# Performance work log

Measured on AMD Instinct MI355X. Metric: run time of the kernel, lower is better.

## Reference

```python
"""Hybrid bidirectional encoder trunk: DEPTH layers, each = adaLN-modulated sandwich-normed parallel-head-group mixer
(multi-head latent attention group + chunked spatial-gating MLP group, concatenated into one output projection),
followed by an adaLN-modulated sandwich-normed SwiGLU FFN. The same parameters are applied to two request groups.

Inputs:  x_prompt (BATCH, SEQ, D_MODEL), x_sample (DEC_BATCH, DEC_SEQ, D_MODEL),
         c_prompt (BATCH, D_MODEL), c_sample (DEC_BATCH, D_MODEL), per-layer weights stacked on a leading DEPTH axis.
Outputs: (y_prompt (BATCH, SEQ, D_MODEL), y_sample (DEC_BATCH, DEC_SEQ, D_MODEL)).
"""
import math
import jax, jax.numpy as jnp
from jax import lax

D_MODEL = 1024
BATCH = 2
SEQ = 8192
DEPTH = 2
DEC_BATCH = 8
DEC_SEQ = 2048

D_MIX = D_MODEL
D_A = D_MIX // 2
D_B = D_MIX - D_A
N_HEADS_A = 8
QK_NOPE = 64
QK_ROPE = 32
V_DIM = D_A // N_HEADS_A
Q_LORA = 384
KV_LORA = 256
ROPE_THETA = 10000.0
Q_BLOCK = 128
CHUNK = 128
G_B = 8
C_B = D_B // G_B
D_FF = ((8 * D_MODEL // 3 + 255) // 256) * 256
EPS = 1e-6
IN_COLS = Q_LORA + KV_LORA + QK_ROPE + 2 * D_B
IN_SPLITS = [Q_LORA, Q_LORA + KV_LORA, Q_LORA + KV_LORA + QK_ROPE, Q_LORA + KV_LORA + QK_ROPE + D_B]
N_MOD = 6


def _rmsnorm(x, g):
    xf = x.astype(jnp.float32)
    y = xf * lax.rsqrt(jnp.mean(xf * xf, axis=-1, keepdims=True) + EPS)
    return (y * g.astype(jnp.float32)).astype(x.dtype)


def _rope(x, cos, sin):
    half = x.shape[-1] // 2
    x1, x2 = x[..., :half], x[..., half:]
    cos = cos.astype(x.dtype)
    sin = sin.astype(x.dtype)
    return jnp.concatenate([x1 * cos - x2 * sin, x1 * sin + x2 * cos], axis=-1)


def _mla_attention(q_nope, q_rope, k_nope, k_rope, val):
    B, S, H, _ = q_nope.shape
    nb = S // Q_BLOCK
    scale = 1.0 / math.sqrt(QK_NOPE + QK_ROPE)
    qn = q_nope.reshape(B, nb, Q_BLOCK, H, QK_NOPE).transpose(1, 0, 2, 3, 4)
    qr = q_rope.reshape(B, nb, Q_BLOCK, H, QK_ROPE).transpose(1, 0, 2, 3, 4)

    def block(args):
        qn_b, qr_b = args
        s = (jnp.einsum('bqhd,bkhd->bhqk', qn_b, k_nope)
             + jnp.einsum('bqhd,bkd->bhqk', qr_b, k_rope))
        p = jax.nn.softmax(s.astype(jnp.float32) * scale, axis=-1)
        return jnp.einsum('bhqk,bkhd->bqhd', p.astype(val.dtype), val)

    out = lax.map(block, (qn, qr))
    return out.transpose(1, 0, 2, 3, 4).reshape(B, S, H * V_DIM)


def _spatial_gating(u, v, w_s, b_s):
    B, S, _ = v.shape
    n = S // CHUNK
    vr = v.reshape(B, n, CHUNK, G_B, C_B)
    mixed = jnp.einsum('gts,bnsgc->bntgc', w_s, vr) + b_s.T[None, None, :, :, None].astype(v.dtype)
    return u * mixed.reshape(B, S, D_B)


def _mixer(h, w_in, g_q_a, w_q_b, g_kv_a, w_kv_b, g_sgu, w_spatial, b_spatial, g_out_a, g_out_b, w_out):
    B, S, _ = h.shape
    z = h @ w_in
    q_a, kv_a, k_r, u, v = jnp.split(z, IN_SPLITS, axis=-1)
    q = (_rmsnorm(q_a, g_q_a) @ w_q_b).reshape(B, S, N_HEADS_A, QK_NOPE + QK_ROPE)
    q_nope, q_rope = q[..., :QK_NOPE], q[..., QK_NOPE:]
    kv = (_rmsnorm(kv_a, g_kv_a) @ w_kv_b).reshape(B, S, N_HEADS_A, QK_NOPE + V_DIM)
    k_nope, val = kv[..., :QK_NOPE], kv[..., QK_NOPE:]
    pos = jnp.arange(S, dtype=jnp.float32)
    inv_freq = ROPE_THETA ** (-jnp.arange(0, QK_ROPE, 2, dtype=jnp.float32) / QK_ROPE)
    ang = pos[:, None] * inv_freq[None, :]
    cos, sin = jnp.cos(ang), jnp.sin(ang)
    q_rope = _rope(q_rope, cos[:, None, :], sin[:, None, :])
    k_rope = _rope(k_r, cos, sin)
    attn = _mla_attention(q_nope, q_rope, k_nope, k_rope, val)
    sgu = _spatial_gating(jax.nn.gelu(u), _rmsnorm(jax.nn.gelu(v), g_sgu), w_spatial, b_spatial)
    merged = jnp.concatenate([_rmsnorm(attn, g_out_a), _rmsnorm(sgu, g_out_b)], axis=-1)
    return merged @ w_out


def _trunk(x, c, params):
    (w_mod, b_mod, g_pre_mix, g_post_mix, g_pre_ffn, g_post_ffn, w_in, g_q_a, w_q_b, g_kv_a, w_kv_b,
     g_sgu, w_spatial, b_spatial, g_out_a, g_out_b, w_out, w_gate, w_up, w_down) = params
    cs = jax.nn.silu(c)
    for l in range(DEPTH):
        mod = (cs @ w_mod[l] + b_mod[l])[:, None, :]
        sh1, sc1, ga1, sh2, sc2, ga2 = jnp.split(mod, N_MOD, axis=-1)
        h = _rmsnorm(x, g_pre_mix[l]) * (1 + sc1) + sh1
        m = _mixer(h, w_in[l], g_q_a[l], w_q_b[l], g_kv_a[l], w_kv_b[l], g_sgu[l], w_spatial[l], b_spatial[l],
                   g_out_a[l], g_out_b[l], w_out[l])
        x = x + ga1 * _rmsnorm(m, g_post_mix[l])
        h = _rmsnorm(x, g_pre_ffn[l]) * (1 + sc2) + sh2
        f = (jax.nn.silu(h @ w_gate[l]) * (h @ w_up[l])) @ w_down[l]
        x = x + ga2 * _rmsnorm(f, g_post_ffn[l])
    return x


def setup_inputs(seed: int = 0) -> dict:
    key = jax.random.key(seed)
    ks = jax.random.split(key, 32)
    f32 = jnp.float32

    def nrm(k, shape, scale):
        return jax.random.normal(k, shape, f32) * scale

    def gain(k, shape):
        return 1.0 + 0.02 * jax.random.normal(k, shape, f32)

    L = DEPTH
    return {
        'x_prompt': nrm(ks[0], (BATCH, SEQ, D_MODEL), 1.0),
        'x_sample': nrm(ks[1], (DEC_BATCH, DEC_SEQ, D_MODEL), 1.0),
        'c_prompt': nrm(ks[2], (BATCH, D_MODEL), 1.0),
        'c_sample': nrm(ks[3], (DEC_BATCH, D_MODEL), 1.0),
        'w_mod': nrm(ks[4], (L, D_MODEL, N_MOD * D_MODEL), 0.5 * D_MODEL ** -0.5),
        'b_mod': nrm(ks[5], (L, N_MOD * D_MODEL), 0.01),
        'g_pre_mix': gain(ks[6], (L, D_MODEL)),
        'g_post_mix': gain(ks[7], (L, D_MODEL)),
        'g_pre_ffn': gain(ks[8], (L, D_MODEL)),
        'g_post_ffn': gain(ks[9], (L, D_MODEL)),
        'w_in': nrm(ks[10], (L, D_MODEL, IN_COLS), D_MODEL ** -0.5),
        'g_q_a': gain(ks[11], (L, Q_LORA)),
        'w_q_b': nrm(ks[12], (L, Q_LORA, N_HEADS_A * (QK_NOPE + QK_ROPE)), Q_LORA ** -0.5),
        'g_kv_a': gain(ks[13], (L, KV_LORA)),
        'w_kv_b': nrm(ks[14], (L, KV_LORA, N_HEADS_A * (QK_NOPE + V_DIM)), KV_LORA ** -0.5),
        'g_sgu': gain(ks[15], (L, D_B)),
        'w_spatial': nrm(ks[16], (L, G_B, CHUNK, CHUNK), CHUNK ** -0.5),
        'b_spatial': 1.0 + nrm(ks[17], (L, G_B, CHUNK), 0.01),
        'g_out_a': gain(ks[18], (L, D_A)),
        'g_out_b': gain(ks[19], (L, D_B)),
        'w_out': nrm(ks[20], (L, D_MIX, D_MODEL), D_MIX ** -0.5),
        'w_gate': nrm(ks[21], (L, D_MODEL, D_FF), D_MODEL ** -0.5),
        'w_up': nrm(ks[22], (L, D_MODEL, D_FF), D_MODEL ** -0.5),
        'w_down': nrm(ks[23], (L, D_FF, D_MODEL), D_FF ** -0.5),
    }


def reference(x_prompt, x_sample, c_prompt, c_sample, w_mod, b_mod, g_pre_mix, g_post_mix, g_pre_ffn, g_post_ffn,
              w_in, g_q_a, w_q_b, g_kv_a, w_kv_b, g_sgu, w_spatial, b_spatial, g_out_a, g_out_b, w_out,
              w_gate, w_up, w_down):
    params = (w_mod, b_mod, g_pre_mix, g_post_mix, g_pre_ffn, g_post_ffn, w_in, g_q_a, w_q_b, g_kv_a, w_kv_b,
              g_sgu, w_spatial, b_spatial, g_out_a, g_out_b, w_out, w_gate, w_up, w_down)
    y_prompt = _trunk(x_prompt, c_prompt, params)
    y_sample = _trunk(x_sample, c_sample, params)
    return (y_prompt, y_sample)
```

## Files before the change

kernel.hip:

```cpp
#include <hip/hip_runtime.h>
#include <hip/hip_cooperative_groups.h>
#include <cstdio>
#include <cstdint>
namespace cg = cooperative_groups;
namespace pg8 {
#define PG8_LAS __attribute__((address_space(3)))
typedef unsigned short bf16_t;
typedef short bf16x8 __attribute__((ext_vector_type(8)));
typedef float f32x4 __attribute__((ext_vector_type(4)));
typedef unsigned u32x4 __attribute__((ext_vector_type(4)));
constexpr int BM = 256, BK = 64, HALF = 128, HTB = HALF * BK * 2  , STAGE_BYTES = 8 * HTB, NXCD = 8, WGM = 8;

__host__ __device__ __forceinline__ int lds_byte(int r, int c) { const int st = (r >> 4) * 2 + (c >> 5), rr = r & 15, cc = c & 31, ob = rr * 64 + cc * 2; return st * 1024 + (ob ^ (((ob >> 9) & 1) << 5)); }
__host__ __device__ __forceinline__ void stage_rc(int b, int& R, int& C) { const int st = b / 1024, sb = b % 1024, swz = sb ^ (((sb >> 9) & 1) << 5); R = (st >> 1) * 16 + swz / 64; C = (st & 1) * 32 + (swz % 64) / 2; }
__host__ __device__ __forceinline__ int perm32(int rho) { const int n = rho >> 4, i = rho & 15; return 8 * (i >> 2) + 4 * n + (i & 3); }

struct Unit { int pm, pn; };
struct Gemm { const bf16_t* A; const bf16_t* Bt; int M, N, K, lda; };

struct StaticOrder {
    int nM, nN, nwg, G, c;
    __host__ __device__ void init(int M, int N, int G_, int c_) { nM = M / BM; nN = N / BM; nwg = nM * nN; G = G_; c = c_; }
    __host__ __device__ bool next(int i, Unit& u) const {
        const long L = (long)i * G + c; if (L >= nwg) return false;
// ... 90 lines not shown
            PG8_STAGE(PG8_SB(0, 1), b2 + hstepB, voffB);
            PG8_WAIT_V(6); PG8_BAR; PG8_MMA(1, 1, At, B1); PG8_BAR;
            PG8_LDB(B0, 1, 0); PG8_SCHED; PG8_LDA(At, 1, 0); PG8_STAGE(PG8_SA(0, 1), a2 + hstepA, voffA);
            PG8_WAIT_L(8); PG8_BAR; PG8_WAIT_L(0); PG8_MMA(0, 0, At, B0); PG8_BAR; PG8_SCHED;
            PG8_LDB(B1, 1, 1); PG8_STAGE(PG8_SB(1, 0), b3, voffB);
            PG8_BAR; PG8_WAIT_L(0); PG8_MMA(0, 1, At, B1); PG8_BAR;
            PG8_LDA(At, 1, 1); PG8_STAGE(PG8_SA(1, 0), a3, voffA);
            PG8_BAR; PG8_WAIT_L(0); PG8_MMA(1, 0, At, B0); PG8_BAR; PG8_SCHED;
            PG8_STAGE(PG8_SB(1, 1), b3 + hstepB, voffB);
            PG8_WAIT_V(6); PG8_BAR; PG8_MMA(1, 1, At, B1); PG8_BAR;
            }
        }
        if constexpr (ALIGN_EPI) { if (wr == 0) PG8_BAR; }
        if constexpr (!Epi::AFTER_DRAIN) { E(acc, cur, wr, wc, fr, fq); S.done(cur); }
        if (!has_next) break;
#pragma unroll
        for (int a = 0; a < 2; ++a)
#pragma unroll
            for (int b = 0; b < 2; ++b)
#pragma unroll
                for (int m = 0; m < 4; ++m)
#pragma unroll
                    for (int n = 0; n < 2; ++n) acc[a][b][m][n] = (f32x4){0.f, 0.f, 0.f, 0.f};
        cur = nxt; cA = nA; cB = nB; ++ui;
        if constexpr (ALIGN_EPI) { if (wr == 1) PG8_BAR; }
    }
    PG8_WAIT_V(0);
    if constexpr (!ALIGN_EPI) { if (wr == 0) PG8_BAR; }
    PG8_BAR;
    if constexpr (Epi::AFTER_DRAIN) { E.fused(acc, cur, wr, wc, fr, fq, lds, wid, lane); S.done(cur); }
#undef PG8_SA
#undef PG8_SB
#undef PG8_STAGE
#undef PG8_LDA
#undef PG8_LDB
#undef PG8_MMA
#undef PG8_WAIT_V
#undef PG8_WAIT_L
#undef PG8_BAR
#undef PG8_SCHED
}
}

#define LAS __attribute__((address_space(3)))
using pg8::bf16_t; using pg8::bf16x8; using pg8::f32x4; using pg8::u32x4;
typedef float f32x16 __attribute__((ext_vector_type(16)));
typedef float f32x2v __attribute__((ext_vector_type(2)));
typedef __bf16 bf16x2v __attribute__((ext_vector_type(2)));
typedef unsigned u32x2 __attribute__((ext_vector_type(2)));

constexpr int T = 32768, TP = 16384, DM = 1024, NLAYER = 2, NCR = 10, NMODC = 6144;
constexpr int INC = 1696, LZ = 1728, ZQ = 0, ZKV = 384, ZKR = 640, ZU = 704, ZV = 1216, ZATT = 192, NIN = 1792;
constexpr int DFF = 2816, NGU = 5632;
constexpr float EPS = 1e-6f;
constexpr float QSCALE = 0.10206207261596577f * 1.4426950408889634f;
constexpr size_t MiB = 1u << 20;
constexpr size_t WS_MOD = 512 * 1024, WS_ROPE = 1 * MiB, WS_SSQ = 2 * MiB, WS_W = 3 * MiB;
constexpr size_t OW_IN = 0, OW_QB = 3670016, OW_KVB = 4259840, OW_OUT = 4784128, OW_GU = 6881280, OW_D = 18415616, OW_S = 24182784, WL = 24444928;
constexpr size_t WS_H = 50 * MiB, WS_Z = 114 * MiB, WS_VT = 222 * MiB, WS_END = 254 * MiB;
static_assert(WS_Z + (size_t)32768 * LZ * 2 <= WS_VT, "z fits");
static_assert(WS_W + 2 * WL <= WS_H, "weights fit");
constexpr int LDS_BYTES = 147456;

struct Args { const float* in[24]; float* out; unsigned char* ws; };
constexpr int TAB_OFF = LDS_BYTES - 256;
typedef const float* cfptr;
#define GAS __attribute__((address_space(1)))
#define EB(xo) ((bf16_t*)((unsigned char*)(xo) + 2048))
#define INP(k) ((const float*)(ws + ((LAS long long*)(lds + TAB_OFF))[k]))

__device__ __forceinline__ float bf_lo(unsigned w) { return __uint_as_float(w << 16); }
__device__ __forceinline__ float bf_hi(unsigned w) { return __uint_as_float(w & 0xffff0000u); }
__device__ __forceinline__ unsigned pk2(float lo, float hi) { f32x2v v = {lo, hi}; bf16x2v b = __builtin_convertvector(v, bf16x2v); return __builtin_bit_cast(unsigned, b); }
__device__ __forceinline__ float wave_sum(float v) {
#pragma unroll
    for (int o = 1; o < 64; o <<= 1) v += __shfl_xor(v, o);
    return v;
}
__device__ __forceinline__ float gelu_tanh(float x) {
    const float u = 0.7978845608028654f * (x + 0.044715f * x * x * x);
    const float e = __builtin_amdgcn_exp2f(-2.8853900817779268f * u);
    return x * __builtin_amdgcn_rcpf(1.0f + e);
}
__device__ __forceinline__ float silu_f(float x) { return x * __builtin_amdgcn_rcpf(1.0f + __builtin_amdgcn_exp2f(-1.4426950408889634f * x)); }
__device__ __forceinline__ int tok_pos(int row) { return row < TP ? (row & 8191) : (row & 2047); }
__device__ __forceinline__ int tok_cr(int row) { return row < TP ? (row >> 13) : 2 + ((row - TP) >> 11); }

namespace pg8 {
template <bool MK> struct EpiStore {
    static constexpr bool PERM = true, AFTER_DRAIN = false, MIDK = MK;
    bf16_t* O; int ldc; int ncols; const float* ssq;
    __device__ __forceinline__ void operator()(const f32x4 (&acc)[2][2][4][2], const Unit& u, int wr, int wc, int fr, int fq) const {
        const int row0 = u.pm * BM + wr * 64 + fr, col0 = u.pn * BM + wc * 32 + 8 * fq;
#pragma unroll
        for (int ai = 0; ai < 2; ++ai)
#pragma unroll
            for (int m = 0; m < 4; ++m) { bf16_t* rowp = O + (size_t)(row0 + ai * HALF + m * 16) * ldc + col0;
#pragma unroll
                for (int bj = 0; bj < 2; ++bj) if (col0 + bj * HALF < ncols) { const f32x4 v0 = acc[ai][bj][m][0], v1 = acc[ai][bj][m][1];
                    u32x4 w; w.x = pk2(v0[0], v0[1]); w.y = pk2(v0[2], v0[3]); w.z = pk2(v1[0], v1[1]); w.w = pk2(v1[2], v1[3]);
                    *(u32x4*)(rowp + bj * HALF) = w; } }
    }
    __device__ __forceinline__ void midk(f32x4 (&acc)[2][2][4][2], const Unit& u, int wr, int fr) const {
#pragma unroll
        for (int ai = 0; ai < 2; ++ai)
#pragma unroll
            for (int m = 0; m < 4; ++m) { int row = u.pm * BM + ai * HALF + wr * 64 + m * 16 + fr; asm volatile("" : "+v"(row) :: "memory"); const f32x4* p = (const f32x4*)(ssq + (size_t)row * 8);
                const f32x4 s0 = p[0], s1 = p[1]; const float s = ((s0[0] + s0[1]) + (s0[2] + s0[3])) + ((s1[0] + s1[1]) + (s1[2] + s1[3]));
                const float rs = rsqrtf(s * (1.0f / 512.0f) + EPS);
#pragma unroll
                for (int bj = 0; bj < 2; ++bj)
#pragma unroll
                    for (int n = 0; n < 2; ++n) acc[ai][bj][m][n] *= rs; }
    }
};
struct EpiQ {
    static constexpr bool PERM = false, AFTER_DRAIN = false, MIDK = false;
    bf16_t* Q; const float* rope; const float* rstd;
    __device__ __forceinline__ void midk(f32x4 (&)[2][2][4][2], const Unit&, int, int) const {}
    __device__ __forceinline__ void operator()(const f32x4 (&acc)[2][2][4][2], const Unit& u, int wr, int wc, int fr, int fq) const {
        const int G0 = 8 * u.pn + wc, part0 = G0 % 3, part1 = (G0 + 4) % 3;
#pragma unroll
        for (int ai = 0; ai < 2; ++ai)
#pragma unroll
            for (int m = 0; m < 4; ++m) { int row = u.pm * BM + ai * HALF + wr * 64 + m * 16 + fr; asm volatile("" : "+v"(row)); bf16_t* rp = Q + (size_t)row * 768 + 32 * G0 + 4 * fq;
                const float rs = rstd[row] * QSCALE;
                f32x4 cs = {1.f, 1.f, 1.f, 1.f}, sn = {0.f, 0.f, 0.f, 0.f};
                if (part0 == 2 || part1 == 2) { const f32x4* t = (const f32x4*)(rope + ((size_t)tok_pos(row) * 16 + 4 * fq) * 2); const f32x4 c0 = t[0], c1 = t[1];
                    cs = (f32x4){c0[0], c0[2], c1[0], c1[2]}; sn = (f32x4){c0[1], c0[3], c1[1], c1[3]}; }
#pragma unroll
                for (int bj = 0; bj < 2; ++bj) { const bool rp2 = (bj == 0 ? part0 : part1) == 2;
                    f32x4 x1 = acc[ai][bj][m][0] * rs, x2 = acc[ai][bj][m][1] * rs;
                    if (rp2) { const f32x4 o1 = x1 * cs - x2 * sn, o2 = x1 * sn + x2 * cs; x1 = o1; x2 = o2; }
                    u32x2 w1, w2; w1.x = pk2(x1[0], x1[1]); w1.y = pk2(x1[2], x1[3]); w2.x = pk2(x2[0], x2[1]); w2.y = pk2(x2[2], x2[3]);
                    *(u32x2*)(rp + 128 * bj) = w1; *(u32x2*)(rp + 128 * bj + 16) = w2; }
                asm volatile("" ::: "memory"); }
    }
};
struct EpiKV {
    static constexpr bool PERM = true, AFTER_DRAIN = false, MIDK = false;
    bf16_t* kn; bf16_t* vt; const float* rstd;
    __device__ __forceinline__ void midk(f32x4 (&)[2][2][4][2], const Unit&, int, int) const {}
    __device__ __forceinline__ void operator()(const f32x4 (&acc)[2][2][4][2], const Unit& u, int wr, int wc, int fr, int fq) const {
        const int sfr = (fr & 3) | ((fr & 4) << 1) | ((fr & 8) >> 1); const int within = 32 * wc + 8 * fq;
#pragma unroll
        for (int ai = 0; ai < 2; ++ai)
#pragma unroll
            for (int m = 0; m < 4; ++m) { int row = u.pm * BM + ai * HALF + wr * 64 + m * 16 + fr; asm volatile("" : "+v"(row)); const float rs = rstd[row];
#pragma unroll
                for (int bj = 0; bj < 2; ++bj) { const int head = 2 * u.pn + bj;
                    const f32x4 v0 = acc[ai][bj][m][0] * rs, v1 = acc[ai][bj][m][1] * rs;
                    u32x4 w; w.x = pk2(v0[0], v0[1]); w.y = pk2(v0[2], v0[3]); w.z = pk2(v1[0], v1[1]); w.w = pk2(v1[2], v1[3]);
                    if (wc < 2) { *(u32x4*)(kn + (size_t)row * LZ + head * 64 + within) = w; }
                    else {
                        const int q = fr & 3;
#define SELW(i) ((i) == 0 ? w.x : (i) == 1 ? w.y : (i) == 2 ? w.z : w.w)
                        const unsigned own = SELW(q), s1 = SELW(q ^ 1), s2 = SELW(q ^ 2), s3 = SELW(q ^ 3);
#undef SELW
                        const unsigned r1 = (unsigned)__builtin_amdgcn_update_dpp(0, (int)s1, 0xB1, 0xf, 0xf, false);
                        const unsigned r2 = (unsigned)__builtin_amdgcn_update_dpp(0, (int)s2, 0x4E, 0xf, 0xf, false);
                        const unsigned r3 = (unsigned)__builtin_amdgcn_update_dpp(0, (int)s3, 0x1B, 0xf, 0xf, false);
#define TOK(j) ((j) == q ? own : (j) == (q ^ 1) ? r1 : (j) == (q ^ 2) ? r2 : r3)
                        const unsigned t0 = TOK(0), t1 = TOK(1), t2 = TOK(2), t3 = TOK(3);
#undef TOK
                        u32x2 lo, hi2; lo.x = __builtin_amdgcn_perm(t1, t0, 0x05040100u); lo.y = __builtin_amdgcn_perm(t3, t2, 0x05040100u);
                        hi2.x = __builtin_amdgcn_perm(t1, t0, 0x07060302u); hi2.y = __builtin_amdgcn_perm(t3, t2, 0x07060302u);
                        bf16_t* vp = vt + (size_t)(head * 64 + within - 64 + 2 * q) * T + ((row & ~15) | (sfr & ~3));
                        *(u32x2*)vp = lo; *(u32x2*)(vp + (size_t)T) = hi2; } }
                asm volatile("" ::: "memory"); }
    }
};
struct EpiGU {
    static constexpr bool PERM = true, AFTER_DRAIN = false, MIDK = false;
    bf16_t* O;
    __device__ __forceinline__ void midk(f32x4 (&)[2][2][4][2], const Unit&, int, int) const {}
    __device__ __forceinline__ void operator()(const f32x4 (&acc)[2][2][4][2], const Unit& u, int wr, int wc, int fr, int fq) const {
        const int col = 128 * u.pn + 32 * wc + 8 * fq;
#pragma unroll
        for (int ai = 0; ai < 2; ++ai)
#pragma unroll
            for (int m = 0; m < 4; ++m) { const int row = u.pm * BM + ai * HALF + wr * 64 + m * 16 + fr;
                const f32x4 g0 = acc[ai][0][m][0], g1 = acc[ai][0][m][1], u0 = acc[ai][1][m][0], u1 = acc[ai][1][m][1];
                u32x4 w; w.x = pk2(silu_f(g0[0]) * u0[0], silu_f(g0[1]) * u0[1]); w.y = pk2(silu_f(g0[2]) * u0[2], silu_f(g0[3]) * u0[3]);
                w.z = pk2(silu_f(g1[0]) * u1[0], silu_f(g1[1]) * u1[1]); w.w = pk2(silu_f(g1[2]) * u1[2], silu_f(g1[3]) * u1[3]);
                *(u32x4*)(O + (size_t)row * DFF + col) = w; }
    }
};
}

__device__ __forceinline__ int rowmap(int mode, int n) { return mode == 0 ? n : mode == 3 ? (n < 672 ? n : n + 32) : (((n >> 7) << 8) + (n & 127) + (mode == 2 ? 128 : 0)); }
__device__ __forceinline__ void transpose_item(const float* W, int K, int N, bf16_t* WT, int mode, const float* gain, LAS float* scr, int item, int lane) {
    const int nblk = N / 32, kb = item / nblk, nb = item % nblk, k0 = 64 * kb, n0 = 32 * nb;
    { const int kq = lane >> 3, nq = lane & 7;
      f32x4 v[8];
#pragma unroll
      for (int i = 0; i < 8; ++i) v[i] = *(const f32x4*)(W + (size_t)(k0 + 8 * i + kq) * N + n0 + 4 * nq);
#pragma unroll
      for (int i = 0; i < 8; ++i) { const int kk = 8 * i + kq; const float gk = gain ? gain[k0 + kk] : 1.0f;
#pragma unroll
          for (int e = 0; e < 4; ++e) scr[kk * 33 + 4 * nq + e] = v[i][e] * gk; } }
    asm volatile("s_waitcnt lgkmcnt(0)" ::: "memory");
    const int c = lane & 7;
#pragma unroll
    for (int j = 0; j < 4; ++j) { const int n = (lane >> 3) + 8 * j; const LAS float* s = scr + (8 * c) * 33 + n;
        u32x4 o; o.x = pk2(s[0 * 33], s[1 * 33]); o.y = pk2(s[2 * 33], s[3 * 33]); o.z = pk2(s[4 * 33], s[5 * 33]); o.w = pk2(s[6 * 33], s[7 * 33]);
        *(u32x4*)(WT + (size_t)rowmap(mode, n0 + n) * K + k0 + 8 * c) = o; }
    asm volatile("s_waitcnt lgkmcnt(0)" ::: "memory");
}

constexpr int WT_I_IN = 16 * 53, WT_I_QB = 6 * 24, WT_I_KVB = 4 * 32, WT_I_OUT = 16 * 32, WT_I_G = 16 * 88, WT_I_D = 44 * 32;
constexpr int WT_NITEMS = WT_I_IN + WT_I_QB + WT_I_KVB + WT_I_OUT + 2 * WT_I_G + WT_I_D;
__device__ __forceinline__ void wt_convert(unsigned char* ws, LAS unsigned char* lds, int l, int it0, int it1, int rank, int nwk, int tid, int lane, int wid) {
    unsigned char* wb = ws + WS_W + (size_t)l * WL;
    if (it0 == 0) {
        const int gtid = rank * 512 + tid, NT = nwk * 512;
        for (int j = gtid; j < 65536; j += NT) { const float* s = INP(16) + (size_t)l * 131072 + 2 * j; ((unsigned*)(wb + OW_S))[j] = pk2(s[0], s[1]); }
        for (int j = gtid; j < 12288; j += NT) { const int r = j >> 7, dr = r < 32 ? 672 + r : 1728 + (r - 32);
            ((u32x4*)(wb + OW_IN))[(size_t)dr * 128 + (j & 127)] = (u32x4){0u, 0u, 0u, 0u}; }
    }
    LAS float* scr = (LAS float*)(lds + 65536) + wid * (64 * 33);
    for (int it = it0 + rank * 8 + wid; it < it1; it += nwk * 8) {
        int r = it;
        if (r < WT_I_IN) { transpose_item(INP(10) + (size_t)l * 1024 * INC, 1024, INC, (bf16_t*)(wb + OW_IN), 3, nullptr, scr, r, lane); continue; } r -= WT_I_IN;
        if (r < WT_I_QB) { transpose_item(INP(12) + (size_t)l * 384 * 768, 384, 768, (bf16_t*)(wb + OW_QB), 0, INP(11) + l * 384, scr, r, lane); continue; } r -= WT_I_QB;
        if (r < WT_I_KVB) { transpose_item(INP(14) + (size_t)l * 256 * 1024, 256, 1024, (bf16_t*)(wb + OW_KVB), 0, INP(13) + l * 256, scr, r, lane); continue; } r -= WT_I_KVB;
        if (r < WT_I_OUT) { const int kb = r / 32; transpose_item(INP(20) + (size_t)l * 1024 * 1024, 1024, 1024, (bf16_t*)(wb + OW_OUT), 0, kb < 8 ? INP(18) + l * 512 : INP(19) + l * 512 - 512, scr, r, lane); continue; } r -= WT_I_OUT;
        if (r < WT_I_G) { transpose_item(INP(21) + (size_t)l * 1024 * DFF, 1024, DFF, (bf16_t*)(wb + OW_GU), 1, nullptr, scr, r, lane); continue; } r -= WT_I_G;
        if (r < WT_I_G) { transpose_item(INP(22) + (size_t)l * 1024 * DFF, 1024, DFF, (bf16_t*)(wb + OW_GU), 2, nullptr, scr, r, lane); continue; } r -= WT_I_G;
        transpose_item(INP(23) + (size_t)l * DFF * 1024, DFF, 1024, (bf16_t*)(wb + OW_D), 0, nullptr, scr, r, lane);
    }
}

__device__ __forceinline__ void p0_phase(unsigned char* ws, LAS unsigned char* lds, const int wv) {
    int tid = wv * 64 + (int)__builtin_amdgcn_mbcnt_hi(~0u, __builtin_amdgcn_mbcnt_lo(~0u, 0u)); asm volatile("" : "+v"(tid)); const int lane = tid & 63, wid = wv;
    const int G = gridDim.x;
    {
        LAS float* cs = (LAS float*)lds; LAS float* red = cs + NCR * 1024;
        float* mod = (float*)(ws + WS_MOD);
        for (int bg = blockIdx.x; bg < 192; bg += G) {
            for (int t = tid; t < NCR * 1024; t += 512) { const int cr = t >> 10, k = t & 1023; const float c = cr < 2 ? INP(2)[cr * 1024 + k] : INP(3)[(cr - 2) * 1024 + k]; cs[t] = silu_f(c); }
            __syncthreads();
            const int l = bg / 96, cb = (bg % 96) * 64;
            const int cg4 = lane & 15, kq = lane >> 4;
            const float* wm = INP(4) + (size_t)l * 1024 * NMODC + cb + 4 * cg4;
            f32x4 acc[NCR];
#pragma unroll
            for (int cr = 0; cr < NCR; ++cr) acc[cr] = (f32x4){0.f, 0.f, 0.f, 0.f};
#pragma unroll 8
            for (int kk = 0; kk < 32; ++kk) { const int k = wid * 128 + 4 * kk + kq; const f32x4 w = *(const f32x4*)(wm + (size_t)k * NMODC);
#pragma unroll
                for (int cr = 0; cr < NCR; ++cr) acc[cr] += w * cs[cr * 1024 + k]; }
#pragma unroll
            for (int cr = 0; cr < NCR; ++cr) {
#pragma unroll
                for (int e = 0; e < 4; ++e) { float s = acc[cr][e]; s += __shfl_xor(s, 16); s += __shfl_xor(s, 32); acc[cr][e] = s; }
                if (kq == 0) *(LAS f32x4*)(red + (wid * NCR + cr) * 64 + 4 * cg4) = acc[cr]; }
            __syncthreads();
            for (int t = tid; t < NCR * 64; t += 512) { const int cr = t >> 6, ln = t & 63; float s = 0.f;
#pragma unroll
                for (int w = 0; w < 8; ++w) s += red[(w * NCR + cr) * 64 + ln];
                mod[(size_t)(l * NCR + cr) * NMODC + cb + ln] = s + INP(5)[l * NMODC + cb + ln]; }
            __syncthreads();
        }
    }
    const int gtid = blockIdx.x * 512 + tid, NT = G * 512;
    {
        float* rope = (float*)(ws + WS_ROPE);
        for (int idx = gtid; idx < 8192 * 16; idx += NT) { const int pos = idx >> 4, i = idx & 15;
            const float inv = exp2f(-(float)i * 0.8304820237218406f);
            const float ang = (float)pos * inv;
            double rev = (double)ang * 0.15915494309189535; rev -= __builtin_rint(rev);
            const float rf = (float)rev;
            rope[2 * idx] = __builtin_amdgcn_cosf(rf); rope[2 * idx + 1] = __builtin_amdgcn_sinf(rf); }
    }
    wt_convert(ws, lds, 0, 0, WT_NITEMS, blockIdx.x, G, tid, lane, wid);
    wt_convert(ws, lds, 1, 0, WT_NITEMS, blockIdx.x, G, tid, lane, wid);
}

struct RowArgs { const bf16_t* src; const float* xin_p; const float* xin_s; float* xout; const float* gpost; const float* ga; const float* gpre; const float* sc; const float* sh; bf16_t* hout; unsigned char* xb; int src_ld, h_ld; };
template <bool HAS_RES, bool HAS_H, bool XIN_BF, bool XOUT_BF>
__device__ __forceinline__ void row_phase(const RowArgs& ra, const int wv) {
    int tid = wv * 64 + (int)__builtin_amdgcn_mbcnt_hi(~0u, __builtin_amdgcn_mbcnt_lo(~0u, 0u)); asm volatile("" : "+v"(tid)); const int lane = tid & 63, wid = wv;
    const int gw = blockIdx.x * 8 + wid, NGW = gridDim.x * 8;
    for (int grp = gw; grp < T / 16; grp += NGW) {
        const int r0 = grp * 16, cr = tok_cr(r0);
        float A[16], B[16], S[16];
#pragma unroll
        for (int j = 0; j < 2; ++j)
#pragma unroll
            for (int q = 0; q < 2; ++q) { const int c = 512 * j + 8 * lane + 4 * q;
                if (HAS_RES) { const f32x4 g = *(const f32x4*)(ra.gpost + c), m = *(const f32x4*)(ra.ga + (size_t)cr * NMODC + c);
#pragma unroll
                    for (int e = 0; e < 4; ++e) A[8 * j + 4 * q + e] = g[e] * m[e]; }
                if (HAS_H) { const f32x4 g = *(const f32x4*)(ra.gpre + c), s1 = *(const f32x4*)(ra.sc + (size_t)cr * NMODC + c), s2 = *(const f32x4*)(ra.sh + (size_t)cr * NMODC + c);
#pragma unroll
                    for (int e = 0; e < 4; ++e) { B[8 * j + 4 * q + e] = g[e] * (1.0f + s1[e]); S[8 * j + 4 * q + e] = s2[e]; } } }
#pragma unroll 2
        for (int i = 0; i < 16; ++i) {
            const int row = r0 + i;
            float x[16];
            if constexpr (XIN_BF) {
#pragma unroll
                for (int j = 0; j < 2; ++j) { const u32x4 w = *(const u32x4*)((const bf16_t*)(ra.xb + (size_t)row * 4096) + 512 * j + 8 * lane);
                    x[8 * j + 0] = bf_lo(w.x); x[8 * j + 1] = bf_hi(w.x); x[8 * j + 2] = bf_lo(w.y); x[8 * j + 3] = bf_hi(w.y);
                    x[8 * j + 4] = bf_lo(w.z); x[8 * j + 5] = bf_hi(w.z); x[8 * j + 6] = bf_lo(w.w); x[8 * j + 7] = bf_hi(w.w); }
            } else {
                const float* xr = row < TP ? ra.xin_p + (size_t)row * DM : ra.xin_s + (size_t)(row - TP) * DM;
#pragma unroll
                for (int j = 0; j < 2; ++j)
#pragma unroll
                    for (int q = 0; q < 2; ++q) { const f32x4 v = *(const f32x4*)(xr + 512 * j + 8 * lane + 4 * q);
#pragma unroll
                        for (int e = 0; e < 4; ++e) x[8 * j + 4 * q + e] = v[e]; }
            }
            if (HAS_RES) {
                float sv[16]; float ss = 0.f;
#pragma unroll
                for (int j = 0; j < 2; ++j) { const u32x4 w = *(const u32x4*)(ra.src + (size_t)row * ra.src_ld + 512 * j + 8 * lane);
                    sv[8 * j + 0] = bf_lo(w.x); sv[8 * j + 1] = bf_hi(w.x); sv[8 * j + 2] = bf_lo(w.y); sv[8 * j + 3] = bf_hi(w.y);
                    sv[8 * j + 4] = bf_lo(w.z); sv[8 * j + 5] = bf_hi(w.z); sv[8 * j + 6] = bf_lo(w.w); sv[8 * j + 7] = bf_hi(w.w); }
#pragma unroll
                for (int e = 0; e < 16; ++e) ss += sv[e] * sv[e];
                const float rs = rsqrtf(wave_sum(ss) * (1.0f / DM) + EPS);
#pragma unroll
                for (int e = 0; e < 16; ++e) x[e] += A[e] * (sv[e] * rs);
                if constexpr (XOUT_BF) {
#pragma unroll
                    for (int j = 0; j < 2; ++j) { u32x4 w; w.x = pk2(x[8 * j], x[8 * j + 1]); w.y = pk2(x[8 * j + 2], x[8 * j + 3]); w.z = pk2(x[8 * j + 4], x[8 * j + 5]); w.w = pk2(x[8 * j + 6], x[8 * j + 7]);
                        *(u32x4*)((bf16_t*)(ra.xb + (size_t)row * 4096) + 512 * j + 8 * lane) = w; }
                } else {
#pragma unroll
                    for (int j = 0; j < 2; ++j)
#pragma unroll
                        for (int q = 0; q < 2; ++q) { const f32x4 v = {x[8 * j + 4 * q], x[8 * j + 4 * q + 1], x[8 * j + 4 * q + 2], x[8 * j + 4 * q + 3]};
                            *(f32x4*)(ra.xout + (size_t)row * DM + 512 * j + 8 * lane + 4 * q) = v; }
                }
            }
            if (HAS_H) {
                float ss = 0.f;
#pragma unroll
                for (int e = 0; e < 16; ++e) ss += x[e] * x[e];
                const float rs = rsqrtf(wave_sum(ss) * (1.0f / DM) + EPS);
#pragma unroll
                for (int j = 0; j < 2; ++j) { u32x4 w; float h[8];
#pragma unroll
                    for (int e = 0; e < 8; ++e) h[e] = x[8 * j + e] * rs * B[8 * j + e] + S[8 * j + e];
                    w.x = pk2(h[0], h[1]); w.y = pk2(h[2], h[3]); w.z = pk2(h[4], h[5]); w.w = pk2(h[6], h[7]);
                    *(u32x4*)(ra.hout + (size_t)row * ra.h_ld + 512 * j + 8 * lane) = w; }
            }
        }
    }
}

__device__ __forceinline__ void mid_phase(unsigned char* ws, int l, LAS unsigned char* lds, const int wv) {
    int tid = wv * 64 + (int)__builtin_amdgcn_mbcnt_hi(~0u, __builtin_amdgcn_mbcnt_lo(~0u, 0u)); asm volatile("" : "+v"(tid)); const int lane = tid & 63, wid = wv;
    bf16_t* z = (bf16_t*)(ws + WS_Z); bf16_t* kr = (bf16_t*)(ws + WS_H) + (size_t)T * 768;
    float* rstdq = (float*)(ws + WS_SSQ); float* rstdkv = rstdq + T;
    const float* rope = (const float*)(ws + WS_ROPE);
    const bf16_t* Wsb = (const bf16_t*)(ws + WS_W + l * WL + OW_S);
    const float* g_sgu = INP(15) + l * 512; const float* b_sp = INP(17) + l * 1024;
    LAS bf16_t* vn = (LAS bf16_t*)lds;
    LAS float* part = (LAS float*)(lds + 131072);
    LAS float* rstd_s = part + 1024;
    const int r32 = lane & 31, hi = lane >> 5;
    for (int ch = blockIdx.x; ch < T / 128; ch += gridDim.x) {
        const int R0 = ch * 128;
        float gs[8];
#pragma unroll
        for (int e = 0; e < 8; ++e) gs[e] = g_sgu[8 * lane + e];
        { const int rrow = R0 + wid * 16 + (lane >> 2), L = lane & 3;
          const u32x4 wr_ = *(const u32x4*)(z + (size_t)rrow * LZ + ZKR + 8 * L);
          const f32x4* tp = (const f32x4*)(rope + ((size_t)tok_pos(rrow) * 16 + 8 * (L & 1)) * 2);
          const f32x4 t0 = tp[0], t1 = tp[1], t2 = tp[2], t3 = tp[3];
          const float cs[8] = {t0[0], t0[2], t1[0], t1[2], t2[0], t2[2], t3[0], t3[2]}, sn[8] = {t0[1], t0[3], t1[1], t1[3], t2[1], t2[3], t3[1], t3[3]};
          float mine[8] = {bf_lo(wr_.x), bf_hi(wr_.x), bf_lo(wr_.y), bf_hi(wr_.y), bf_lo(wr_.z), bf_hi(wr_.z), bf_lo(wr_.w), bf_hi(wr_.w)}; float o[8];
#pragma unroll
          for (int e = 0; e < 8; ++e) { const float oth = __shfl_xor(mine[e], 2); o[e] = L < 2 ? (mine[e] * cs[e] - oth * sn[e]) : (oth * sn[e] + mine[e] * cs[e]); }
          u32x4 w; w.x = pk2(o[0], o[1]); w.y = pk2(o[2], o[3]); w.z = pk2(o[4], o[5]); w.w = pk2(o[6], o[7]);
          *(u32x4*)(kr + (size_t)rrow * 32 + 8 * L) = w; }
#pragma unroll 1
        for (int i0 = 0; i0 < 16; i0 += 4) {
            u32x4 wqa[4], wkva[4], wva[4];
#pragma unroll
            for (int k = 0; k < 4; ++k) { const bf16_t* zr = z + (size_t)(R0 + wid * 16 + i0 + k) * LZ;
                wqa[k] = (u32x4){0u, 0u, 0u, 0u}; wkva[k] = (u32x4){0u, 0u, 0u, 0u};
                if (lane < 48) wqa[k] = *(const u32x4*)(zr + ZQ + 8 * lane);
                if (lane < 32) wkva[k] = *(const u32x4*)(zr + ZKV + 8 * lane);
                wva[k] = *(const u32x4*)(zr + ZV + 8 * lane); }
#pragma unroll
            for (int k = 0; k < 4; ++k) {
                const int lr = wid * 16 + i0 + k, row = R0 + lr; const u32x4 wq = wqa[k], wkv = wkva[k], wv = wva[k];
                float sq = 0.f, skv = 0.f;
                { const float f0 = bf_lo(wq.x), f1 = bf_hi(wq.x), f2 = bf_lo(wq.y), f3 = bf_hi(wq.y), f4 = bf_lo(wq.z), f5 = bf_hi(wq.z), f6 = bf_lo(wq.w), f7 = bf_hi(wq.w);
                  sq = (f0 * f0 + f1 * f1) + (f2 * f2 + f3 * f3) + (f4 * f4 + f5 * f5) + (f6 * f6 + f7 * f7); }
                { const float f0 = bf_lo(wkv.x), f1 = bf_hi(wkv.x), f2 = bf_lo(wkv.y), f3 = bf_hi(wkv.y), f4 = bf_lo(wkv.z), f5 = bf_hi(wkv.z), f6 = bf_lo(wkv.w), f7 = bf_hi(wkv.w);
                  skv = (f0 * f0 + f1 * f1) + (f2 * f2 + f3 * f3) + (f4 * f4 + f5 * f5) + (f6 * f6 + f7 * f7); }
                float gv[8];
                gv[0] = gelu_tanh(bf_lo(wv.x)); gv[1] = gelu_tanh(bf_hi(wv.x)); gv[2] = gelu_tanh(bf_lo(wv.y)); gv[3] = gelu_tanh(bf_hi(wv.y));
                gv[4] = gelu_tanh(bf_lo(wv.z)); gv[5] = gelu_tanh(bf_hi(wv.z)); gv[6] = gelu_tanh(bf_lo(wv.w)); gv[7] = gelu_tanh(bf_hi(wv.w));
                float sv = 0.f;
#pragma unroll
                for (int e = 0; e < 8; ++e) sv += gv[e] * gv[e];
                sq = wave_sum(sq); skv = wave_sum(skv); sv = wave_sum(sv);
                if (lane == 0) { rstdq[row] = rsqrtf(sq * (1.0f / 384.0f) + EPS); rstdkv[row] = rsqrtf(skv * (1.0f / 256.0f) + EPS); }
                const float rv = rsqrtf(sv * (1.0f / 512.0f) + EPS);
                { u32x4 o; o.x = pk2(gv[0] * rv * gs[0], gv[1] * rv * gs[1]); o.y = pk2(gv[2] * rv * gs[2], gv[3] * rv * gs[3]);
                  o.z = pk2(gv[4] * rv * gs[4], gv[5] * rv * gs[5]); o.w = pk2(gv[6] * rv * gs[6], gv[7] * rv * gs[7]);
                  *(LAS u32x4*)(vn + lr * 512 + 8 * lane) = o; }
            }
        }
        __syncthreads();
        const int g = wid;
        f32x16 acc[2][4];
#pragma unroll
        for (int ct = 0; ct < 2; ++ct)
#pragma unroll
            for (int tt = 0; tt < 4; ++tt)
#pragma unroll
                for (int r = 0; r < 16; ++r) acc[ct][tt][r] = 0.f;
#pragma unroll 1
        for (int ks = 0; ks < 8; ++ks) {
            bf16x8 af[2], bfr[4];
#pragma unroll
            for (int ct = 0; ct < 2; ++ct)
#pragma unroll
                for (int e = 0; e < 8; ++e) af[ct][e] = (short)vn[(16 * ks + 8 * hi + e) * 512 + 64 * g + 32 * ct + r32];
#pragma unroll
            for (int tt = 0; tt < 4; ++tt) bfr[tt] = *(const bf16x8*)(Wsb + ((size_t)(g * 128 + 32 * tt + r32) * 128 + 16 * ks + 8 * hi));
#pragma unroll
// ... 125 lines not shown
#pragma unroll
              for (int h2 = 0; h2 < 2; ++h2) { bf16x8 vf[4];
#pragma unroll
                  for (int s = 0; s < 2; ++s) { vf[2 * s] = *(const LAS bf16x8*)(Vb + (2 * h2 + s) * 32); vf[2 * s + 1] = *(const LAS bf16x8*)(Vb + 32 * VROW + (2 * h2 + s) * 32); }
#pragma unroll
                  for (int s = 0; s < 2; ++s) {
                      const bf16x8 pb = __builtin_bit_cast(bf16x8, pw[2 * h2 + s]);
                      o0 = __builtin_amdgcn_mfma_f32_32x32x16_bf16(vf[2 * s], pb, o0, 0, 0, 0);
                      o1 = __builtin_amdgcn_mfma_f32_32x32x16_bf16(vf[2 * s + 1], pb, o1, 0, 0, 0); } } }
            if (__any(lchk > 1.0e12f)) {
                const float dl = fmaxf(floorf(__builtin_amdgcn_logf(lchk)), 0.f); const float f = __builtin_amdgcn_exp2f(-dl);
                lsum *= f; const float nm = negm[0] - dl;
#pragma unroll
                for (int r = 0; r < 16; ++r) { sn0[r] -= dl; sn1[r] -= dl; o0[r] *= f; o1[r] *= f; negm[r] = nm; }
            }
            sc0 = sn0; sc1 = sn1; vb3 = vb3n;
        }
        __syncthreads();
        lsum += __shfl_xor(lsum, 32);
        const float inv = 1.0f / lsum;
        bf16_t* orow = z + (size_t)qrow * LZ + ZATT + head * 64;
        float sq = 0.f;
#pragma unroll
        for (int rq = 0; rq < 4; ++rq) {
            const float a0 = o0[4 * rq] * inv, a1 = o0[4 * rq + 1] * inv, a2 = o0[4 * rq + 2] * inv, a3 = o0[4 * rq + 3] * inv;
            const float b0 = o1[4 * rq] * inv, b1 = o1[4 * rq + 1] * inv, b2 = o1[4 * rq + 2] * inv, b3 = o1[4 * rq + 3] * inv;
            sq += (a0 * a0 + a1 * a1) + (a2 * a2 + a3 * a3) + (b0 * b0 + b1 * b1) + (b2 * b2 + b3 * b3);
            u32x2 w0, w1; w0.x = pk2(a0, a1); w0.y = pk2(a2, a3); w1.x = pk2(b0, b1); w1.y = pk2(b2, b3);
            *(u32x2*)(orow + 8 * rq + 4 * hi) = w0; *(u32x2*)(orow + 32 + 8 * rq + 4 * hi) = w1;
        }
        sq += __shfl_xor(sq, 32);
        if (hi == 0) ssq[(size_t)qrow * 8 + head] = sq;
    }
}

#define XB_TMO      128
#define XB_XCNT(j)  (256  + 64 * (j))
#define XB_XSUB(j)  (1280 + 64 * (j))
#define XB_XGEN(j)  (2304 + 64 * (j))
#define XB_TOP      3328
#define XB_TOPGEN   3392
#define XCD_BAR_WORDS 3456
#define XB_SPIN_CAP (1u << 18)

__device__ __forceinline__ unsigned xb_ld(unsigned* p)              { return __hip_atomic_load(p, __ATOMIC_RELAXED, __HIP_MEMORY_SCOPE_AGENT); }
__device__ __forceinline__ unsigned xb_add(unsigned* p, unsigned v) { return __hip_atomic_fetch_add(p, v, __ATOMIC_RELAXED, __HIP_MEMORY_SCOPE_AGENT); }
__device__ __forceinline__ unsigned xb_xcc_id() { return (unsigned)__builtin_amdgcn_s_getreg((3 << 11) | 20) & 0xFu; }
#define XB_SPIN(cond, bar) do { unsigned _sp = 0; while (cond) { __builtin_amdgcn_s_sleep(1); \
    if ((++_sp & 255u) == 0u) { if (xb_ld(&(bar)[XB_TMO])) break; if (_sp > XB_SPIN_CAP) { atomicAdd(&(bar)[XB_TMO], 1u); break; } } } } while (0)

struct XcdBarrier {
    unsigned* bar; unsigned x;
    volatile LAS unsigned* st;
};

__device__ __forceinline__ XcdBarrier xcd_barrier_post(unsigned* bar, volatile LAS unsigned* st, const bool t0  ) {
    XcdBarrier b; b.bar = bar; b.x = xb_xcc_id(); b.st = st;
    if (t0) (void)xb_add(&bar[XB_XCNT(b.x)], 1u);
    return b;
}
__device__ __forceinline__ void xcd_barrier_complete(unsigned* bar, unsigned x, unsigned& nloc, unsigned& nx) {
    const unsigned G = gridDim.x * gridDim.y * gridDim.z;
    unsigned sum, cnt, mine, sp = 0u;
    for (;;) {
        sum = 0u; cnt = 0u; mine = 0u;
#pragma unroll
        for (unsigned j = 0; j < 16; ++j) { const unsigned c = xb_ld(&bar[XB_XCNT(j)]); sum += c; cnt += (c > 0u) ? 1u : 0u; mine = (j == x) ? c : mine; }
        if (sum == G) break;
        __builtin_amdgcn_s_sleep(1);
        if ((++sp & 255u) == 0u) { if (xb_ld(&bar[XB_TMO])) break; if (sp > XB_SPIN_CAP) { atomicAdd(&bar[XB_TMO], 1u); break; } }
    }
    nloc = mine > 0u ? mine : 1u; nx = cnt > 0u ? cnt : 1u;
}

__device__ __forceinline__ void xcd_barrier(const XcdBarrier& b, const int wv) {
    asm volatile("s_waitcnt vmcnt(0)" ::: "memory");
    __syncthreads();
    if (wv == 0 && (int)__builtin_amdgcn_mbcnt_hi(~0u, __builtin_amdgcn_mbcnt_lo(~0u, 0u)) == 0) {
        unsigned* bar = b.bar; unsigned bx = b.x; asm volatile("" : "+s"(bx));
        __builtin_amdgcn_s_waitcnt(0);
        unsigned nloc = b.st[0], nx = b.st[1];
        if (nloc == 0u) { xcd_barrier_complete(bar, bx, nloc, nx); b.st[0] = nloc; b.st[1] = nx; }
        const unsigned old = xb_add(&bar[XB_XSUB(bx)], 1u);
        const unsigned gen = old / nloc;
        if (old + 1u == (gen + 1u) * nloc) {
            __builtin_amdgcn_fence(__ATOMIC_RELEASE, "agent");
            asm volatile("s_waitcnt vmcnt(0)" ::: "memory");
            const unsigned og = xb_add(&bar[XB_TOP], 1u);
            const unsigned tg = og / nx;
            if (og + 1u == (tg + 1u) * nx) xb_add(&bar[XB_TOPGEN], 1u);
            else XB_SPIN(xb_ld(&bar[XB_TOPGEN]) == tg, bar);
            __builtin_amdgcn_fence(__ATOMIC_ACQUIRE, "agent");
            xb_add(&bar[XB_XGEN(bx)], 1u);
            asm volatile("s_waitcnt vmcnt(0)" ::: "memory");
        } else {
            XB_SPIN(xb_ld(&bar[XB_XGEN(bx)]) == gen, bar);
            __builtin_amdgcn_fence(__ATOMIC_ACQUIRE, "agent");
            asm volatile("s_waitcnt vmcnt(0)" ::: "memory");
        }
    }
    __syncthreads();
}

__global__ void __launch_bounds__(512, 2) fwd_kernel(Args a) {
    __shared__ __attribute__((aligned(16))) unsigned char lds_raw[LDS_BYTES];
    cg::grid_group grid = cg::this_grid();
    LAS unsigned char* lds = (LAS unsigned char*)lds_raw;
    const int wv = __builtin_amdgcn_readfirstlane((int)threadIdx.x >> 6);
    const bool t0 = wv == 0 && (int)__builtin_amdgcn_mbcnt_hi(~0u, __builtin_amdgcn_mbcnt_lo(~0u, 0u)) == 0;
    unsigned char* ws = a.ws;

    if (t0) { LAS long long* tab = (LAS long long*)(lds + TAB_OFF); ((LAS unsigned*)(lds + TAB_OFF + 224))[0] = 0u; ((LAS unsigned*)(lds + TAB_OFF + 224))[1] = 0u;
        tab[0] = (long long)((const unsigned char*)a.in[0] - (const unsigned char*)a.ws);
        tab[1] = (long long)((const unsigned char*)a.in[1] - (const unsigned char*)a.ws);
        tab[2] = (long long)((const unsigned char*)a.in[2] - (const unsigned char*)a.ws);
        tab[3] = (long long)((const unsigned char*)a.in[3] - (const unsigned char*)a.ws);
        tab[4] = (long long)((const unsigned char*)a.in[4] - (const unsigned char*)a.ws);
        tab[5] = (long long)((const unsigned char*)a.in[5] - (const unsigned char*)a.ws);
        tab[6] = (long long)((const unsigned char*)a.in[6] - (const unsigned char*)a.ws);
        tab[7] = (long long)((const unsigned char*)a.in[7] - (const unsigned char*)a.ws);
        tab[8] = (long long)((const unsigned char*)a.in[8] - (const unsigned char*)a.ws);
        tab[9] = (long long)((const unsigned char*)a.in[9] - (const unsigned char*)a.ws);
        tab[10] = (long long)((const unsigned char*)a.in[10] - (const unsigned char*)a.ws);
        tab[11] = (long long)((const unsigned char*)a.in[11] - (const unsigned char*)a.ws);
        tab[12] = (long long)((const unsigned char*)a.in[12] - (const unsigned char*)a.ws);
        tab[13] = (long long)((const unsigned char*)a.in[13] - (const unsigned char*)a.ws);
        tab[14] = (long long)((const unsigned char*)a.in[14] - (const unsigned char*)a.ws);
        tab[15] = (long long)((const unsigned char*)a.in[15] - (const unsigned char*)a.ws);
        tab[16] = (long long)((const unsigned char*)a.in[16] - (const unsigned char*)a.ws);
        tab[17] = (long long)((const unsigned char*)a.in[17] - (const unsigned char*)a.ws);
        tab[18] = (long long)((const unsigned char*)a.in[18] - (const unsigned char*)a.ws);
        tab[19] = (long long)((const unsigned char*)a.in[19] - (const unsigned char*)a.ws);
        tab[20] = (long long)((const unsigned char*)a.in[20] - (const unsigned char*)a.ws);
        tab[21] = (long long)((const unsigned char*)a.in[21] - (const unsigned char*)a.ws);
        tab[22] = (long long)((const unsigned char*)a.in[22] - (const unsigned char*)a.ws);
        tab[23] = (long long)((const unsigned char*)a.in[23] - (const unsigned char*)a.ws);
    }
    __syncthreads();
    const XcdBarrier bar = xcd_barrier_post((unsigned*)ws, (volatile LAS unsigned*)(lds + TAB_OFF + 224), t0);
    float* const xout = a.out;
#define WSL(w) size_t w##_z = 0; asm volatile("" : "+s"(w##_z)); unsigned char* w = ws + w##_z
#define HB(w) ((bf16_t*)((w) + WS_H))
#define ZB(w) ((bf16_t*)((w) + WS_Z))
#define MODP(w) ((const float*)((w) + WS_MOD))
    p0_phase(ws, lds, wv);
    grid.sync();
    { WSL(w); RowArgs ra{nullptr, INP(0), INP(1), nullptr, nullptr, nullptr, INP(6), MODP(w) + 1024, MODP(w), HB(w), nullptr, 0, DM}; row_phase<false, true, false, true>(ra, wv); }
    xcd_barrier(bar, wv);
#pragma unroll 1
    for (int l = 0; l < NLAYER; ++l) {
        { WSL(w); int Gl = gridDim.x, bl = blockIdx.x; asm volatile("" : "+s"(Gl), "+s"(bl));
          pg8::Gemm g{HB(w), (const bf16_t*)(w + WS_W + (size_t)l * WL + OW_IN), T, NIN, 1024, 1024}; pg8::StaticOrder S; S.init(T, NIN, Gl, bl);
          pg8::EpiStore<false> E{ZB(w), LZ, LZ, nullptr}; pg8::gemm_phase<pg8::EpiStore<false>, pg8::StaticOrder, true, true>(lds, g, S, E, wv); }
        xcd_barrier(bar, wv);
        { WSL(w); mid_phase(w, l, lds, wv); }
        xcd_barrier(bar, wv);
        { WSL(w); int Gl = gridDim.x, bl = blockIdx.x; asm volatile("" : "+s"(Gl), "+s"(bl));
          pg8::Gemm g{ZB(w) + ZQ, (const bf16_t*)(w + WS_W + (size_t)l * WL + OW_QB), T, 768, 384, LZ}; pg8::StaticOrder S; S.init(T, 768, Gl, bl);
          pg8::EpiQ E{HB(w), (const float*)(w + WS_ROPE), (const float*)(w + WS_SSQ)}; pg8::gemm_phase<pg8::EpiQ, pg8::StaticOrder, true, true>(lds, g, S, E, wv); }
        { WSL(w); int Gl = gridDim.x, bl = blockIdx.x; asm volatile("" : "+s"(Gl), "+s"(bl));
          pg8::Gemm g{ZB(w) + ZKV, (const bf16_t*)(w + WS_W + (size_t)l * WL + OW_KVB), T, 1024, 256, LZ}; pg8::StaticOrder S; S.init(T, 1024, Gl, bl);
          pg8::EpiKV E{ZB(w) + ZV, (bf16_t*)(w + WS_VT), (const float*)(w + WS_SSQ) + T}; pg8::gemm_phase<pg8::EpiKV, pg8::StaticOrder, true, true>(lds, g, S, E, wv); }
        xcd_barrier(bar, wv);
        { WSL(w); attn_phase(w, lds, wv); }
        xcd_barrier(bar, wv);
        { WSL(w); int Gl = gridDim.x, bl = blockIdx.x; asm volatile("" : "+s"(Gl), "+s"(bl));
          pg8::Gemm g{ZB(w) + ZATT, (const bf16_t*)(w + WS_W + (size_t)l * WL + OW_OUT), T, 1024, 1024, LZ}; pg8::StaticOrder S; S.init(T, 1024, Gl, bl);
          pg8::EpiStore<true> E{HB(w), DM, DM, (const float*)(w + WS_SSQ)}; pg8::gemm_phase<pg8::EpiStore<true>, pg8::StaticOrder, true, true>(lds, g, S, E, wv); }
        xcd_barrier(bar, wv);
        { WSL(w); const float* modl = MODP(w) + (size_t)l * NCR * NMODC;
          RowArgs ra{HB(w), INP(0), INP(1), nullptr, INP(7) + l * DM, modl + 2048, INP(8) + l * DM, modl + 4096, modl + 3072, EB(xout), (unsigned char*)xout, DM, 2048};
          if (l == 0) row_phase<true, true, false, true>(ra, wv); else row_phase<true, true, true, true>(ra, wv); }
        xcd_barrier(bar, wv);
        { WSL(w); int Gl = gridDim.x, bl = blockIdx.x; asm volatile("" : "+s"(Gl), "+s"(bl));
          pg8::Gemm g{EB(xout), (const bf16_t*)(w + WS_W + (size_t)l * WL + OW_GU), T, NGU, 1024, 2048}; pg8::StaticOrder S; S.init(T, NGU, Gl, bl);
          pg8::EpiGU E{HB(w)}; pg8::gemm_phase<pg8::EpiGU, pg8::StaticOrder, true, true>(lds, g, S, E, wv); }
        xcd_barrier(bar, wv);
        { WSL(w); int Gl = gridDim.x, bl = blockIdx.x; asm volatile("" : "+s"(Gl), "+s"(bl));
          pg8::Gemm g{HB(w), (const bf16_t*)(w + WS_W + (size_t)l * WL + OW_D), T, 1024, DFF, DFF}; pg8::StaticOrder S; S.init(T, 1024, Gl, bl);
          pg8::EpiStore<false> E{EB(xout), 2048, DM, nullptr}; pg8::gemm_phase<pg8::EpiStore<false>, pg8::StaticOrder, true, true>(lds, g, S, E, wv); }
        xcd_barrier(bar, wv);
        if (l + 1 < NLAYER) {
            WSL(w); const float* modl = MODP(w) + (size_t)l * NCR * NMODC; const float* modn = modl + NCR * NMODC;
            RowArgs ra{EB(xout), nullptr, nullptr, nullptr, INP(9) + l * DM, modl + 5120, INP(6) + (l + 1) * DM, modn + 1024, modn, HB(w), (unsigned char*)xout, 2048, DM};
            row_phase<true, true, true, true>(ra, wv);
            xcd_barrier(bar, wv);
        } else {
            WSL(w); const float* modl = MODP(w) + (size_t)l * NCR * NMODC;
            RowArgs ra{EB(xout), nullptr, nullptr, xout, INP(9) + l * DM, modl + 5120, nullptr, nullptr, nullptr, nullptr, (unsigned char*)xout, 2048, 0};
            row_phase<true, false, true, false>(ra, wv);
        }
    }
}

extern "C" void kernel_launch(void* const* d_in, const int* in_sizes, int n_in, void* d_out, int out_size, void* d_ws, size_t ws_size, hipStream_t stream) {
    static int grid = 0;
    if (grid == 0) {
        if (n_in != 24 || out_size != T * DM || ws_size < WS_END) { fprintf(stderr, "kernel_launch: unexpected problem (n_in %d out %d ws %zu)\n", n_in, out_size, ws_size); grid = -1; return; }
        int dev = 0, cus = 0, per_cu = 0;
        hipGetDevice(&dev); hipDeviceGetAttribute(&cus, hipDeviceAttributeMultiprocessorCount, dev);
        hipOccupancyMaxActiveBlocksPerMultiprocessor(&per_cu, (const void*)fwd_kernel, 512, 0);
        if (per_cu < 1) per_cu = 1;
        grid = cus * per_cu;
        fprintf(stderr, "kernel_launch: grid %d (cus %d x %d)\n", grid, cus, per_cu);
    }
    if (grid < 0) return;
    if (hipMemsetAsync(d_ws, 0, 16384, stream) != hipSuccess) { fprintf(stderr, "kernel_launch: memset failed\n"); return; }
    Args a{};
    for (int i = 0; i < 24; ++i) a.in[i] = (const float*)d_in[i];
    a.out = (float*)d_out; a.ws = (unsigned char*)d_ws;
    void* args[] = {&a};
    hipError_t e = hipLaunchCooperativeKernel((const void*)fwd_kernel, dim3(grid), dim3(512), args, 0, stream);
    if (e != hipSuccess) fprintf(stderr, "cooperative launch failed: %s (grid %d)\n", hipGetErrorString(e), grid);
}
```

Before: 2.823 ms.

## Overlap layer-1 weight conversion with idle blocks in layer-0 GEMM tails; simplify V-transpose store

Layer 1's weight conversion no longer runs in the prologue. It is split into two ranges and handed to the blocks that sit idle in the last round of the layer-0 input GEMM and Q GEMM, filling tail-wave slack. The KV epilogue's DPP-shuffle transposed V store is also replaced by eight scalar 16-bit strided stores per thread. That store change drops the cross-lane shuffles but issues many narrow uncoalesced writes, and moving the conversion relies on it finishing before layer 1 reads those weights.

```diff
diff --git a/kernel.hip b/kernel.hip
--- a/kernel.hip
+++ b/kernel.hip
@@ -266,21 +266,9 @@
                     const f32x4 v0 = acc[ai][bj][m][0] * rs, v1 = acc[ai][bj][m][1] * rs;
                     u32x4 w; w.x = pk2(v0[0], v0[1]); w.y = pk2(v0[2], v0[3]); w.z = pk2(v1[0], v1[1]); w.w = pk2(v1[2], v1[3]);
                     if (wc < 2) { *(u32x4*)(kn + (size_t)row * LZ + head * 64 + within) = w; }
-                    else {
-                        const int q = fr & 3;
-#define SELW(i) ((i) == 0 ? w.x : (i) == 1 ? w.y : (i) == 2 ? w.z : w.w)
-                        const unsigned own = SELW(q), s1 = SELW(q ^ 1), s2 = SELW(q ^ 2), s3 = SELW(q ^ 3);
-#undef SELW
-                        const unsigned r1 = (unsigned)__builtin_amdgcn_update_dpp(0, (int)s1, 0xB1, 0xf, 0xf, false);
-                        const unsigned r2 = (unsigned)__builtin_amdgcn_update_dpp(0, (int)s2, 0x4E, 0xf, 0xf, false);
-                        const unsigned r3 = (unsigned)__builtin_amdgcn_update_dpp(0, (int)s3, 0x1B, 0xf, 0xf, false);
-#define TOK(j) ((j) == q ? own : (j) == (q ^ 1) ? r1 : (j) == (q ^ 2) ? r2 : r3)
-                        const unsigned t0 = TOK(0), t1 = TOK(1), t2 = TOK(2), t3 = TOK(3);
-#undef TOK
-                        u32x2 lo, hi2; lo.x = __builtin_amdgcn_perm(t1, t0, 0x05040100u); lo.y = __builtin_amdgcn_perm(t3, t2, 0x05040100u);
-                        hi2.x = __builtin_amdgcn_perm(t1, t0, 0x07060302u); hi2.y = __builtin_amdgcn_perm(t3, t2, 0x07060302u);
-                        bf16_t* vp = vt + (size_t)(head * 64 + within - 64 + 2 * q) * T + ((row & ~15) | (sfr & ~3));
-                        *(u32x2*)vp = lo; *(u32x2*)(vp + (size_t)T) = hi2; } }
+                    else { bf16_t* vp = vt + (size_t)(head * 64 + within - 64) * T + ((row & ~15) | sfr);
+                        vp[0] = (bf16_t)(w.x & 0xffffu); vp[(size_t)T] = (bf16_t)(w.x >> 16); vp[(size_t)2 * T] = (bf16_t)(w.y & 0xffffu); vp[(size_t)3 * T] = (bf16_t)(w.y >> 16);
+                        vp[(size_t)4 * T] = (bf16_t)(w.z & 0xffffu); vp[(size_t)5 * T] = (bf16_t)(w.z >> 16); vp[(size_t)6 * T] = (bf16_t)(w.w & 0xffffu); vp[(size_t)7 * T] = (bf16_t)(w.w >> 16); } }
                 asm volatile("" ::: "memory"); }
     }
 };
@@ -388,7 +376,6 @@
             rope[2 * idx] = __builtin_amdgcn_cosf(rf); rope[2 * idx + 1] = __builtin_amdgcn_sinf(rf); }
     }
     wt_convert(ws, lds, 0, 0, WT_NITEMS, blockIdx.x, G, tid, lane, wid);
-    wt_convert(ws, lds, 1, 0, WT_NITEMS, blockIdx.x, G, tid, lane, wid);
 }
 
 struct RowArgs { const bf16_t* src; const float* xin_p; const float* xin_s; float* xout; const float* gpost; const float* ga; const float* gpre; const float* sc; const float* sh; bf16_t* hout; unsigned char* xb; int src_ld, h_ld; };
@@ -820,12 +807,28 @@
         { WSL(w); int Gl = gridDim.x, bl = blockIdx.x; asm volatile("" : "+s"(Gl), "+s"(bl));
           pg8::Gemm g{HB(w), (const bf16_t*)(w + WS_W + (size_t)l * WL + OW_IN), T, NIN, 1024, 1024}; pg8::StaticOrder S; S.init(T, NIN, Gl, bl);
           pg8::EpiStore<false> E{ZB(w), LZ, LZ, nullptr}; pg8::gemm_phase<pg8::EpiStore<false>, pg8::StaticOrder, true, true>(lds, g, S, E, wv); }
+        if (l == 0) {
+            WSL(w2); int G2 = gridDim.x, b2 = blockIdx.x; asm volatile("" : "+s"(G2), "+s"(b2));
+            const int nu = (T / 256) * (NIN / 256), rounds = (nu + G2 - 1) / G2, first_idle = nu - (rounds - 1) * G2, nidle = G2 - first_idle;
+            int wvl_ = wv; asm volatile("" : "+s"(wvl_)); unsigned z_ = 0u; asm volatile("" : "+v"(z_));
+            int tid2 = wvl_ * 64 + (int)__builtin_amdgcn_mbcnt_hi(~0u, __builtin_amdgcn_mbcnt_lo(~0u, z_)); asm volatile("" : "+v"(tid2));
+            if (nidle == 0) wt_convert(w2, lds, 1, 0, 3500, b2, G2, tid2, tid2 & 63, wv);
+            else if (b2 >= first_idle) wt_convert(w2, lds, 1, 0, 3500, b2 - first_idle, nidle, tid2, tid2 & 63, wv);
+            __syncthreads(); }
         xcd_barrier(bar, wv);
         { WSL(w); mid_phase(w, l, lds, wv); }
         xcd_barrier(bar, wv);
         { WSL(w); int Gl = gridDim.x, bl = blockIdx.x; asm volatile("" : "+s"(Gl), "+s"(bl));
           pg8::Gemm g{ZB(w) + ZQ, (const bf16_t*)(w + WS_W + (size_t)l * WL + OW_QB), T, 768, 384, LZ}; pg8::StaticOrder S; S.init(T, 768, Gl, bl);
           pg8::EpiQ E{HB(w), (const float*)(w + WS_ROPE), (const float*)(w + WS_SSQ)}; pg8::gemm_phase<pg8::EpiQ, pg8::StaticOrder, true, true>(lds, g, S, E, wv); }
+        if (l == 0) {
+            WSL(w2); int G2 = gridDim.x, b2 = blockIdx.x; asm volatile("" : "+s"(G2), "+s"(b2));
+            const int nu = (T / 256) * (768 / 256), rounds = (nu + G2 - 1) / G2, first_idle = nu - (rounds - 1) * G2, nidle = G2 - first_idle;
+            int wvl_ = wv; asm volatile("" : "+s"(wvl_)); unsigned z_ = 0u; asm volatile("" : "+v"(z_));
+            int tid2 = wvl_ * 64 + (int)__builtin_amdgcn_mbcnt_hi(~0u, __builtin_amdgcn_mbcnt_lo(~0u, z_)); asm volatile("" : "+v"(tid2));
+            if (nidle == 0) wt_convert(w2, lds, 1, 3500, WT_NITEMS, b2, G2, tid2, tid2 & 63, wv);
+            else if (b2 >= first_idle) wt_convert(w2, lds, 1, 3500, WT_NITEMS, b2 - first_idle, nidle, tid2, tid2 & 63, wv);
+            __syncthreads(); }
         { WSL(w); int Gl = gridDim.x, bl = blockIdx.x; asm volatile("" : "+s"(Gl), "+s"(bl));
           pg8::Gemm g{ZB(w) + ZKV, (const bf16_t*)(w + WS_W + (size_t)l * WL + OW_KVB), T, 1024, 256, LZ}; pg8::StaticOrder S; S.init(T, 1024, Gl, bl);
           pg8::EpiKV E{ZB(w) + ZV, (bf16_t*)(w + WS_VT), (const float*)(w + WS_SSQ) + T}; pg8::gemm_phase<pg8::EpiKV, pg8::StaticOrder, true, true>(lds, g, S, E, wv); }
```

New measurement: 2.806 ms (median of 2 runs). Within noise of the previous version (-0.6%).
